# Performance work log

Hardware: AMD Instinct MI355X
Metric: run time of the kernel (lower is better)

The kernel has to match this reference:

```python
"""One post-norm DeepNorm hybrid decoder layer (DEPTH=1).

Residual stream h (BATCH, SEQ, D_MODEL) is the normalised input of every mixer.
Token-mixing sub-layer (parallel branches, Griffin-style gated merge):
  proj = h @ w_in -> [pool channels | SSD z | SSD xBC | SSD dt | 2 gate logits]
  branch A: causal multi-scale average pooling minus identity (windows 2/4/8/16
            on four channel groups, cumulative-sum form), per-group linear map,
            per-channel scale                                  -> D_MODEL wide
  branch B: Mamba-2 SSD (depthwise causal conv on x/B/C, grouped B/C, chunked
            scan, SiLU-gated RMSNorm), projected 2*D_MODEL -> D_MODEL
  merged = sigmoid(g_A) * y_A + sigmoid(g_B) * y_B ; mix = merged @ w_out
  h <- LayerNorm(alpha * h + mix)
Channel mixer: h <- LayerNorm(alpha * h + relu(h @ w_up)^2 @ w_down)
Input x: (BATCH, SEQ, D_MODEL) float32.  Output: (BATCH, SEQ, D_MODEL).
"""
import jax, jax.numpy as jnp
from jax import lax
import numpy as np

D_MODEL = 1024
BATCH = 32
SEQ = 2048
DEPTH = 1

POOL_WIDTH = D_MODEL
POOL_WINDOWS = (2, 4, 8, 16)
POOL_GROUPS = len(POOL_WINDOWS)
POOL_GROUP_WIDTH = POOL_WIDTH // POOL_GROUPS
SSD_EXPAND = 2
SSD_INNER = SSD_EXPAND * D_MODEL
SSD_HEAD_DIM = 64
SSD_HEADS = SSD_INNER // SSD_HEAD_DIM
SSD_GROUPS = 8
SSD_HEADS_PER_GROUP = SSD_HEADS // SSD_GROUPS
SSD_STATE = 128
SSD_CONV = 4
SSD_CHUNK = 256
SSD_CONV_DIM = SSD_INNER + 2 * SSD_GROUPS * SSD_STATE
SSD_NORM_GROUP = SSD_INNER // SSD_GROUPS
D_FF = 4 * D_MODEL
N_BRANCHES = 2
OFF_POOL = POOL_WIDTH
OFF_Z = OFF_POOL + SSD_INNER
OFF_XBC = OFF_Z + SSD_CONV_DIM
OFF_DT = OFF_XBC + SSD_HEADS
IN_PROJ_WIDTH = OFF_DT + N_BRANCHES * D_MODEL
DEEPNORM_ALPHA = (2.0 * DEPTH) ** 0.25
DEEPNORM_BETA = (8.0 * DEPTH) ** -0.25
LN_EPS = 1e-5
RMS_EPS = 1e-5


def layer_norm(x, g, b):
    xf = x.astype(jnp.float32)
    mu = jnp.mean(xf, axis=-1, keepdims=True)
    var = jnp.mean(jnp.square(xf - mu), axis=-1, keepdims=True)
    return ((xf - mu) * lax.rsqrt(var + LN_EPS) * g + b).astype(x.dtype)


def causal_multiscale_pool(u):
    """u (B,S,POOL_WIDTH) -> trailing-window mean minus token, (B,S,G,Cg) f32."""
    bsz, s, _ = u.shape
    uf = u.astype(jnp.float32).reshape(bsz, s, POOL_GROUPS, POOL_GROUP_WIDTH)
    cs = jnp.cumsum(uf, axis=1)
    pos = jnp.arange(1, s + 1, dtype=jnp.float32)
    outs = []
    for gi, w in enumerate(POOL_WINDOWS):
        csg = cs[:, :, gi]
        lag = jnp.pad(csg, ((0, 0), (w, 0), (0, 0)))[:, :s]
        cnt = jnp.minimum(pos, float(w))[None, :, None]
        outs.append((csg - lag) / cnt)
    pooled = jnp.stack(outs, axis=2)
    return pooled - uf


def causal_depthwise_conv(u, w, b):
    """u (B,S,C), w (K,C), b (C,): y_t = sum_k w_k * u_{t-K+1+k} + b."""
    k_width = w.shape[0]
    s = u.shape[1]
    up = jnp.pad(u, ((0, 0), (k_width - 1, 0), (0, 0)))
    y = up[:, 0:s] * w[0]
    for k in range(1, k_width):
        y = y + up[:, k:k + s] * w[k]
    return y + b


def segsum_exp(a):
    """a (..., T) -> L (..., T, T), L[i,j] = exp(sum_{j<k<=i} a_k) for i>=j else 0."""
    t = a.shape[-1]
    cs = jnp.cumsum(a, axis=-1)
    seg = cs[..., :, None] - cs[..., None, :]
    mask = jnp.tril(jnp.ones((t, t), dtype=bool))
    return jnp.exp(jnp.where(mask, seg, -jnp.inf))


def ssd_chunked(xdt, da, bm, cm):
    """Mamba-2 SSD over chunks.
    xdt (B,S,G,R,P) = x*dt ; da (B,S,G,R) = A*dt ; bm, cm (B,S,G,N).
    Returns y (B,S,G,R,P) with h_t = exp(da_t) h_{t-1} + B_t xdt_t^T, y_t = h_t C_t.
    """
    bsz, s = xdt.shape[:2]
    n_chunks = -(-s // SSD_CHUNK)
    pad = n_chunks * SSD_CHUNK - s

    def to_chunks(t):
        t = jnp.pad(t, ((0, 0), (0, pad)) + ((0, 0),) * (t.ndim - 2))
        return t.reshape((bsz, n_chunks, SSD_CHUNK) + t.shape[2:])

    xc, ac, bc, cc = to_chunks(xdt), to_chunks(da), to_chunks(bm), to_chunks(cm)
    a_cs = jnp.cumsum(ac, axis=2)
    lmat = segsum_exp(jnp.moveaxis(ac, 2, -1))
    cb = jnp.einsum('bclgn,bcsgn->bcgls', cc, bc)
    y_diag = jnp.einsum('bcgls,bcgrls,bcsgrp->bclgrp', cb, lmat, xc)
    decay_to_end = jnp.exp(a_cs[:, :, -1:] - a_cs)
    states = jnp.einsum('bclgn,bclgr,bclgrp->bcgrpn', bc, decay_to_end, xc)
    chunk_decay = jnp.exp(a_cs[:, :, -1])

    def step(h, inp):
        s_c, d_c = inp
        return d_c[..., None, None] * h + s_c, h

    h0 = jnp.zeros_like(states[:, 0])
    _, prev = lax.scan(step, h0, (jnp.moveaxis(states, 1, 0), jnp.moveaxis(chunk_decay, 1, 0)))
    prev = jnp.moveaxis(prev, 0, 1)
    y_off = jnp.einsum('bclgn,bcgrpn,bclgr->bclgrp', cc, prev, jnp.exp(a_cs))
    y = (y_diag + y_off).reshape((bsz, n_chunks * SSD_CHUNK) + xdt.shape[2:])
    return y[:, :s]


def hybrid_layer(h, w_in, b_gates, conv_w, conv_b, dt_bias, a_log, d_skip,
                 ssd_norm_w, w_ssd_proj, w_pool_group, pool_scale, w_out,
                 ln1_g, ln1_b, w_up, w_down, ln2_g, ln2_b):
    bsz, s, _ = h.shape
    proj = h @ w_in
    u_pool, z, xbc, dt_raw, gate_logits = jnp.split(
        proj, [OFF_POOL, OFF_Z, OFF_XBC, OFF_DT], axis=-1)
    gates = jax.nn.sigmoid((gate_logits + b_gates).astype(jnp.float32))
    gates = gates.reshape(bsz, s, N_BRANCHES, D_MODEL)

    pooled = causal_multiscale_pool(u_pool)
    y_pool = jnp.einsum('bsgc,gcd->bsgd', pooled, w_pool_group)
    y_pool = y_pool.reshape(bsz, s, POOL_WIDTH) * pool_scale

    xbc = jax.nn.silu(causal_depthwise_conv(xbc, conv_w, conv_b))
    xs, bm, cm = jnp.split(xbc, [SSD_INNER, SSD_INNER + SSD_GROUPS * SSD_STATE], axis=-1)
    xs = xs.astype(jnp.float32).reshape(bsz, s, SSD_GROUPS, SSD_HEADS_PER_GROUP, SSD_HEAD_DIM)
    bm = bm.astype(jnp.float32).reshape(bsz, s, SSD_GROUPS, SSD_STATE)
    cm = cm.astype(jnp.float32).reshape(bsz, s, SSD_GROUPS, SSD_STATE)
    dt = jax.nn.softplus(dt_raw.astype(jnp.float32) + dt_bias)
    dt = dt.reshape(bsz, s, SSD_GROUPS, SSD_HEADS_PER_GROUP)
    a = -jnp.exp(a_log.astype(jnp.float32)).reshape(SSD_GROUPS, SSD_HEADS_PER_GROUP)
    d = d_skip.astype(jnp.float32).reshape(SSD_GROUPS, SSD_HEADS_PER_GROUP)
    y = ssd_chunked(xs * dt[..., None], dt * a, bm, cm) + d[..., None] * xs
    y = y.reshape(bsz, s, SSD_INNER)
    yg = (y * jax.nn.silu(z.astype(jnp.float32))).reshape(bsz, s, SSD_GROUPS, SSD_NORM_GROUP)
    yg = yg * lax.rsqrt(jnp.mean(jnp.square(yg), axis=-1, keepdims=True) + RMS_EPS)
    yg = yg.reshape(bsz, s, SSD_INNER) * ssd_norm_w
    y_ssd = yg.astype(h.dtype) @ w_ssd_proj

    merged = gates[:, :, 0] * y_pool + gates[:, :, 1] * y_ssd
    mix = merged.astype(h.dtype) @ w_out
    h = layer_norm(DEEPNORM_ALPHA * h + mix, ln1_g, ln1_b)

    ff = jnp.square(jax.nn.relu(h @ w_up)) @ w_down
    h = layer_norm(DEEPNORM_ALPHA * h + ff, ln2_g, ln2_b)
    return h


def setup_inputs(seed: int = 0) -> dict:
    key = jax.random.key(seed)
    ks = jax.random.split(key, 20)
    nrm = lambda k, shape: jax.random.normal(k, shape, dtype=jnp.float32)
    x = nrm(ks[0], (BATCH, SEQ, D_MODEL))
    w_in = nrm(ks[1], (DEPTH, D_MODEL, IN_PROJ_WIDTH)) * D_MODEL ** -0.5
    b_gates = 0.1 * nrm(ks[2], (DEPTH, N_BRANCHES * D_MODEL))
    conv_w = nrm(ks[3], (DEPTH, SSD_CONV, SSD_CONV_DIM)) * SSD_CONV ** -0.5
    conv_b = 0.02 * nrm(ks[4], (DEPTH, SSD_CONV_DIM))
    dt0 = jnp.exp(jax.random.uniform(ks[5], (DEPTH, SSD_HEADS), dtype=jnp.float32,
                                     minval=np.log(1e-3), maxval=np.log(1e-1)))
    dt_bias = dt0 + jnp.log(-jnp.expm1(-dt0))
    a_log = jnp.log(jax.random.uniform(ks[6], (DEPTH, SSD_HEADS), dtype=jnp.float32,
                                       minval=1.0, maxval=16.0))
    d_skip = 1.0 + 0.1 * nrm(ks[7], (DEPTH, SSD_HEADS))
    ssd_norm_w = 1.0 + 0.02 * nrm(ks[8], (DEPTH, SSD_INNER))
    w_ssd_proj = nrm(ks[9], (DEPTH, SSD_INNER, D_MODEL)) * SSD_INNER ** -0.5
    w_pool_group = nrm(ks[10], (DEPTH, POOL_GROUPS, POOL_GROUP_WIDTH, POOL_GROUP_WIDTH)) * POOL_GROUP_WIDTH ** -0.5
    pool_scale = 1.0 + 0.02 * nrm(ks[11], (DEPTH, POOL_WIDTH))
    w_out = nrm(ks[12], (DEPTH, D_MODEL, D_MODEL)) * (D_MODEL ** -0.5 * DEEPNORM_BETA)
    ln1_g = 1.0 + 0.02 * nrm(ks[13], (DEPTH, D_MODEL))
    ln1_b = 0.02 * nrm(ks[14], (DEPTH, D_MODEL))
    w_up = nrm(ks[15], (DEPTH, D_MODEL, D_FF)) * D_MODEL ** -0.5
    w_down = nrm(ks[16], (DEPTH, D_FF, D_MODEL)) * (D_FF ** -0.5 * DEEPNORM_BETA)
    ln2_g = 1.0 + 0.02 * nrm(ks[17], (DEPTH, D_MODEL))
    ln2_b = 0.02 * nrm(ks[18], (DEPTH, D_MODEL))
    return {"x": x, "w_in": w_in, "b_gates": b_gates, "conv_w": conv_w, "conv_b": conv_b,
            "dt_bias": dt_bias, "a_log": a_log, "d_skip": d_skip, "ssd_norm_w": ssd_norm_w,
            "w_ssd_proj": w_ssd_proj, "w_pool_group": w_pool_group, "pool_scale": pool_scale,
            "w_out": w_out, "ln1_g": ln1_g, "ln1_b": ln1_b, "w_up": w_up, "w_down": w_down,
            "ln2_g": ln2_g, "ln2_b": ln2_b}


def reference(x, w_in, b_gates, conv_w, conv_b, dt_bias, a_log, d_skip, ssd_norm_w,
              w_ssd_proj, w_pool_group, pool_scale, w_out, ln1_g, ln1_b, w_up, w_down,
              ln2_g, ln2_b):
    h = x
    for layer in range(DEPTH):
        h = hybrid_layer(h, w_in[layer], b_gates[layer], conv_w[layer], conv_b[layer],
                         dt_bias[layer], a_log[layer], d_skip[layer], ssd_norm_w[layer],
                         w_ssd_proj[layer], w_pool_group[layer], pool_scale[layer],
                         w_out[layer], ln1_g[layer], ln1_b[layer], w_up[layer],
                         w_down[layer], ln2_g[layer], ln2_b[layer])
    return h
```

## Files before the change

kernel.hip:

```cpp
#include <hip/hip_runtime.h>
#include <hip/hip_cooperative_groups.h>
#include <cstdio>
namespace cg = cooperative_groups;

#define LAS __attribute__((address_space(3)))
typedef unsigned short bf16_t;
typedef short bf16x8 __attribute__((ext_vector_type(8)));
typedef float f32x4 __attribute__((ext_vector_type(4)));
typedef float f32x2 __attribute__((ext_vector_type(2)));
typedef unsigned u32x4 __attribute__((ext_vector_type(4)));
typedef unsigned u32x2 __attribute__((ext_vector_type(2)));

constexpr int T_TOK = 65536, SEQ = 2048, DM = 1024, DFF = 4096;
constexpr int N1 = 6400;
constexpr int N2 = 3072;
constexpr float ALPHA = 1.189207115002721f;
constexpr float LN_EPS = 1e-5f, RMS_EPS = 1e-5f;
constexpr size_t MiB = 1024ull * 1024ull;
constexpr size_t WS_RA = 0;
constexpr size_t WS_RB = 512 * MiB;
constexpr size_t WS_RC = 768 * MiB;
constexpr size_t WS_DT = 896 * MiB;
constexpr size_t WS_W  = 904 * MiB;
constexpr size_t WS_WIN1 = WS_W;
constexpr size_t WS_WIN2 = WS_WIN1 + (size_t)N1 * 1024 * 2;
constexpr size_t WS_WP   = WS_WIN2 + (size_t)N2 * 1024 * 2;
constexpr size_t WS_WSSD = WS_WP + (size_t)1024 * 256 * 2;
constexpr size_t WS_WOUT = WS_WSSD + (size_t)1024 * 2048 * 2;
constexpr size_t WS_WUP  = WS_WOUT + (size_t)1024 * 1024 * 2;
constexpr size_t WS_WDN  = WS_WUP + (size_t)4096 * 1024 * 2;
constexpr size_t WS_END  = WS_WDN + (size_t)4096 * 1024 * 2;
constexpr int LDS_BYTES = 160000;
constexpr int NPHASE = 11;

struct Params { const float* in[19]; float* out; unsigned char* ws; int ph_lo, ph_hi; };

__device__ __forceinline__ unsigned cvt_pk_bf16(float lo, float hi) { unsigned r; asm volatile("v_cvt_pk_bf16_f32 %0, %1, %2" : "=v"(r) : "v"(lo), "v"(hi)); return r; }
__device__ __forceinline__ float bf_lo(unsigned u) { return __uint_as_float(u << 16); }
__device__ __forceinline__ float bf_hi(unsigned u) { return __uint_as_float(u & 0xffff0000u); }
__device__ __forceinline__ float bf2f(bf16_t b) { return __uint_as_float(((unsigned)b) << 16); }
__device__ __forceinline__ float sigmoidf_(float v) { return __builtin_amdgcn_rcpf(1.0f + __expf(-v)); }
__device__ __forceinline__ float siluf_(float v) { return v * __builtin_amdgcn_rcpf(1.0f + __expf(-v)); }
__device__ __forceinline__ float softplusf_(float v) { return fmaxf(v, 0.f) + log1pf(__expf(-fabsf(v))); }
__device__ __forceinline__ u32x4 pack8(f32x4 a, f32x4 b) { u32x4 w; w.x = cvt_pk_bf16(a[0], a[1]); w.y = cvt_pk_bf16(a[2], a[3]); w.z = cvt_pk_bf16(b[0], b[1]); w.w = cvt_pk_bf16(b[2], b[3]); return w; }
__device__ __forceinline__ void unpack8(u32x4 w, f32x4& a, f32x4& b) { a = (f32x4){bf_lo(w.x), bf_hi(w.x), bf_lo(w.y), bf_hi(w.y)}; b = (f32x4){bf_lo(w.z), bf_hi(w.z), bf_lo(w.w), bf_hi(w.w)}; }

namespace pg8 {
constexpr int BM = 256, BK = 64, HALF = 128, HTB = HALF * BK * 2, STAGE_BYTES = 8 * HTB, NXCD = 8, WGM = 8;
__device__ __forceinline__ int lds_byte(int r, int c) { const int st = (r >> 4) * 2 + (c >> 5), rr = r & 15, cc = c & 31, ob = rr * 64 + cc * 2; return st * 1024 + (ob ^ (((ob >> 9) & 1) << 5)); }
__device__ __forceinline__ void stage_rc(int b, int& R, int& C) { const int st = b / 1024, sb = b % 1024, swz = sb ^ (((sb >> 9) & 1) << 5); R = (st >> 1) * 16 + swz / 64; C = (st & 1) * 32 + (swz % 64) / 2; }
__device__ __forceinline__ int perm32(int rho) { const int n = rho >> 4, i = rho & 15; return 8 * (i >> 2) + 4 * n + (i & 3); }
struct Unit { int pm, pn; };
struct Gemm { const bf16_t* A; const bf16_t* Bt; int M, N, K, lda, ldb, a_pn_bytes; };
struct StaticOrder {
    int nM, nN, nwg, G, c;
    __device__ void init(int M, int N, int G_, int c_) { nM = M / BM; nN = N / BM; nwg = nM * nN; G = G_; c = c_; }
    __device__ bool next(int i, Unit& u) const {
        const long L = (long)i * G + c; if (L >= nwg) return false;
        int wgid = (int)L; { const int q = nwg / NXCD, r = nwg % NXCD, xcd = wgid % NXCD, off = wgid / NXCD; wgid = (xcd < r ? xcd * (q + 1) : r * (q + 1) + (xcd - r) * q) + off; }
        const int nig = WGM * nN, gid = wgid / nig, fm = gid * WGM, gsz = (nM - fm) < WGM ? (nM - fm) : WGM;
        u.pm = fm + ((wgid % nig) % gsz); u.pn = (wgid % nig) / gsz; return true;
    }
};

template <int OFF> __device__ __forceinline__ void ds_rd128(bf16x8& dst, unsigned addr) { asm volatile("ds_read_b128 %0, %1 offset:%2" : "=v"(dst) : "v"(addr), "n"(OFF)); }
template <class Epi>
__device__ __forceinline__ void gemm_phase(LAS unsigned char* lds, const Gemm g, const StaticOrder& S, const Epi& E) {
    int tid_l = threadIdx.x; asm volatile("" : "+v"(tid_l));
    const int tid = tid_l, wid = __builtin_amdgcn_readfirstlane(tid >> 6), lane = tid & 63, wr = wid >> 2, wc = wid & 3, fr = lane & 15, fq = lane >> 4;
    const int K = g.K, nt = K / BK;
    unsigned voffA[2], voffB[2];
#pragma unroll
    for (int i = 0; i < 2; ++i) { int R, C; stage_rc(tid * 16 + i * 8192, R, C); const int Rb = Epi::PERM ? ((R & ~31) + perm32(R & 31)) : R;
        voffA[i] = (unsigned)(R * g.lda + C) * 2u; voffB[i] = (unsigned)(Rb * g.ldb + C) * 2u; }
    const size_t kstep = (size_t)(BK * 2);
    const size_t hsA = (size_t)HALF * g.lda * 2, hsB = (size_t)HALF * g.ldb * 2;
    const size_t tsA = 2 * hsA, tsB = 2 * hsB;
    const unsigned ldsw = (unsigned)wid * 1024u;
    const int aoff = lds_byte(wr * 64 + fr, fq * 8), boff = lds_byte(wc * 32 + fr, fq * 8);
    const unsigned aaddr = (unsigned)(unsigned long long)(lds + aoff), baddr = (unsigned)(unsigned long long)(lds + 4 * HTB + boff);
#define PG8_SA(b, h) (((b) * 2 + (h)) * HTB)
#define PG8_SB(b, h) ((4 + (b) * 2 + (h)) * HTB)
#define PG8_STAGE(bufoff, gbase, voff) do { _Pragma("unroll") for (int _i = 0; _i < 2; ++_i) \
        __builtin_amdgcn_global_load_lds((const unsigned*)((const char*)(gbase) + (voff)[_i]), (LAS unsigned*)(lds + (bufoff) + ldsw + _i * 8192), 16, 0, 0); } while (0)
#define PG8_LDA(dst, b, h) do { _Pragma("unroll") for (int m = 0; m < 4; ++m) _Pragma("unroll") for (int k = 0; k < 2; ++k) dst[m][k] = *(const LAS bf16x8*)(lds + PG8_SA(b, h) + aoff + m * 2048 + k * 1024); } while (0)
#define PG8_LDB(dst, b, h) do { _Pragma("unroll") for (int n = 0; n < 2; ++n) _Pragma("unroll") for (int k = 0; k < 2; ++k) dst[n][k] = *(const LAS bf16x8*)(lds + PG8_SB(b, h) + boff + n * 2048 + k * 1024); } while (0)
#define PG8_MMA(ai, bj, At, Bt) do { __builtin_amdgcn_s_setprio(1); _Pragma("unroll") for (int m = 0; m < 4; ++m) _Pragma("unroll") for (int n = 0; n < 2; ++n) _Pragma("unroll") for (int k = 0; k < 2; ++k) \
        acc[ai][bj][m][n] = __builtin_amdgcn_mfma_f32_16x16x32_bf16(Bt[n][k], At[m][k], acc[ai][bj][m][n], 0, 0, 0); __builtin_amdgcn_s_setprio(0); } while (0)
#define PG8_RDA(dst, b, h) do { ds_rd128<PG8_SA(b, h) + 0 * 2048>(dst[0][0], aaddr); ds_rd128<PG8_SA(b, h) + 1 * 2048>(dst[1][0], aaddr); ds_rd128<PG8_SA(b, h) + 2 * 2048>(dst[2][0], aaddr); ds_rd128<PG8_SA(b, h) + 3 * 2048>(dst[3][0], aaddr); \
        ds_rd128<PG8_SA(b, h) + 0 * 2048 + 1024>(dst[0][1], aaddr); ds_rd128<PG8_SA(b, h) + 1 * 2048 + 1024>(dst[1][1], aaddr); ds_rd128<PG8_SA(b, h) + 2 * 2048 + 1024>(dst[2][1], aaddr); ds_rd128<PG8_SA(b, h) + 3 * 2048 + 1024>(dst[3][1], aaddr); } while (0)
#define PG8_RDB(dst, b, h) do { ds_rd128<PG8_SA(b, h)>(dst[0][0], baddr); ds_rd128<PG8_SA(b, h) + 2048>(dst[1][0], baddr); ds_rd128<PG8_SA(b, h) + 1024>(dst[0][1], baddr); ds_rd128<PG8_SA(b, h) + 2048 + 1024>(dst[1][1], baddr); } while (0)
#define PG8_WAITA(n, F, k) asm volatile("s_waitcnt lgkmcnt(" #n ")" : "+v"(F[0][k]), "+v"(F[1][k]), "+v"(F[2][k]), "+v"(F[3][k]) :: "memory")
#define PG8_WAITB(n, F, k) asm volatile("s_waitcnt lgkmcnt(" #n ")" : "+v"(F[0][k]), "+v"(F[1][k]) :: "memory")
#define PG8_WAITAB(n, FA, FB) asm volatile("s_waitcnt lgkmcnt(" #n ")" : "+v"(FA[0][0]), "+v"(FA[1][0]), "+v"(FA[2][0]), "+v"(FA[3][0]), "+v"(FB[0][0]), "+v"(FB[1][0]), "+v"(FB[0][1]), "+v"(FB[1][1]) :: "memory")
#define PG8_MMAK(ai, bj, At, Bt, k) do { _Pragma("unroll") for (int m = 0; m < 4; ++m) _Pragma("unroll") for (int n = 0; n < 2; ++n) \
        acc[ai][bj][m][n] = __builtin_amdgcn_mfma_f32_16x16x32_bf16(Bt[n][k], At[m][k], acc[ai][bj][m][n], 0, 0, 0); } while (0)
#define PG8_PRIO(x) __builtin_amdgcn_s_setprio(x)
#define PG8_WAIT_V(n) asm volatile("s_waitcnt vmcnt(" #n ")" ::: "memory")
#define PG8_WAIT_L(n) asm volatile("s_waitcnt lgkmcnt(" #n ")" ::: "memory")
#define PG8_BAR __builtin_amdgcn_s_barrier()
#define PG8_SCHED __builtin_amdgcn_sched_barrier(0)
    Unit cur, nxt; int ui = 0;
    if (!S.next(0, cur)) return;
    f32x4 acc[2][2][4][2];
#pragma unroll
    for (int a = 0; a < 2; ++a)
#pragma unroll
        for (int b = 0; b < 2; ++b)
#pragma unroll
            for (int m = 0; m < 4; ++m)
#pragma unroll
                for (int n = 0; n < 2; ++n) acc[a][b][m][n] = (f32x4){0.f, 0.f, 0.f, 0.f};
    bf16x8 At[4][2], B0[2][2], B1[2][2];
    const char* cA = (const char*)g.A + (size_t)cur.pm * tsA + (size_t)cur.pn * g.a_pn_bytes; const char* cB = (const char*)g.Bt + (size_t)cur.pn * tsB;
    PG8_STAGE(PG8_SB(0, 0), cB, voffB); PG8_STAGE(PG8_SA(0, 0), cA, voffA); PG8_STAGE(PG8_SB(0, 1), cB + hsB, voffB); PG8_STAGE(PG8_SA(0, 1), cA + hsA, voffA);
    if (wr == 1) PG8_BAR;
    PG8_WAIT_V(4); PG8_BAR;
    PG8_STAGE(PG8_SB(1, 0), cB + kstep, voffB); PG8_STAGE(PG8_SA(1, 0), cA + kstep, voffA); PG8_STAGE(PG8_SB(1, 1), cB + hsB + kstep, voffB);
    PG8_WAIT_V(6); PG8_BAR;
    PG8_RDB(B0, 0, 0);
    for (;;) {
        const bool has_next = S.next(ui + 1, nxt);
        const char* nA = has_next ? (const char*)g.A + (size_t)nxt.pm * tsA + (size_t)nxt.pn * g.a_pn_bytes : cA; const char* nB = has_next ? (const char*)g.Bt + (size_t)nxt.pn * tsB : cB;
#pragma unroll 1
        for (int t = 0; t < nt; t += 2) {
            const bool last = (t == nt - 2);
            const char* a1 = cA + (size_t)(t + 1) * kstep;
            const char* a2 = last ? nA : cA + (size_t)(t + 2) * kstep; const char* b2 = last ? nB : cB + (size_t)(t + 2) * kstep;
            const char* a3 = a2 + kstep; const char* b3 = b2 + kstep;
            PG8_RDA(At, 0, 0); PG8_STAGE(PG8_SA(1, 1), a1 + hsA, voffA);
            PG8_WAIT_V(10); PG8_BAR; PG8_PRIO(1); PG8_WAITAB(4, At, B0); PG8_SCHED; PG8_MMAK(0, 0, At, B0, 0); PG8_SCHED; PG8_WAITA(0, At, 1); PG8_SCHED; PG8_MMAK(0, 0, At, B0, 1); PG8_PRIO(0); PG8_BAR; PG8_SCHED;
            PG8_RDB(B1, 0, 1); PG8_STAGE(PG8_SB(0, 0), b2, voffB);
            PG8_WAIT_V(10); PG8_BAR; PG8_PRIO(1); PG8_WAITB(2, B1, 0); PG8_SCHED; PG8_MMAK(0, 1, At, B1, 0); PG8_SCHED; PG8_WAITB(0, B1, 1); PG8_SCHED; PG8_MMAK(0, 1, At, B1, 1); PG8_PRIO(0); PG8_BAR; PG8_SCHED;
            PG8_RDA(At, 0, 1); PG8_STAGE(PG8_SA(0, 0), a2, voffA);
            PG8_WAIT_V(10); PG8_BAR; PG8_PRIO(1); PG8_WAITA(4, At, 0); PG8_SCHED; PG8_MMAK(1, 0, At, B0, 0); PG8_SCHED; PG8_WAITA(0, At, 1); PG8_SCHED; PG8_MMAK(1, 0, At, B0, 1); PG8_PRIO(0); PG8_BAR; PG8_SCHED;
            PG8_RDB(B0, 1, 0); PG8_STAGE(PG8_SB(0, 1), b2 + hsB, voffB);
            PG8_WAIT_V(10); PG8_BAR; PG8_MMA(1, 1, At, B1); PG8_BAR; PG8_SCHED;
            PG8_RDA(At, 1, 0); PG8_STAGE(PG8_SA(0, 1), a2 + hsA, voffA);
            PG8_WAIT_V(10); PG8_BAR; PG8_PRIO(1); PG8_WAITAB(4, At, B0); PG8_SCHED; PG8_MMAK(0, 0, At, B0, 0); PG8_SCHED; PG8_WAITA(0, At, 1); PG8_SCHED; PG8_MMAK(0, 0, At, B0, 1); PG8_PRIO(0); PG8_BAR; PG8_SCHED;
            PG8_RDB(B1, 1, 1); PG8_STAGE(PG8_SB(1, 0), b3, voffB);
            PG8_WAIT_V(10); PG8_BAR; PG8_PRIO(1); PG8_WAITB(2, B1, 0); PG8_SCHED; PG8_MMAK(0, 1, At, B1, 0); PG8_SCHED; PG8_WAITB(0, B1, 1); PG8_SCHED; PG8_MMAK(0, 1, At, B1, 1); PG8_PRIO(0); PG8_BAR; PG8_SCHED;
            PG8_RDA(At, 1, 1); PG8_STAGE(PG8_SA(1, 0), a3, voffA);
            PG8_WAIT_V(10); PG8_BAR; PG8_PRIO(1); PG8_WAITA(4, At, 0); PG8_SCHED; PG8_MMAK(1, 0, At, B0, 0); PG8_SCHED; PG8_WAITA(0, At, 1); PG8_SCHED; PG8_MMAK(1, 0, At, B0, 1); PG8_PRIO(0); PG8_BAR; PG8_SCHED;
            if (!last) PG8_RDB(B0, 0, 0);
            PG8_STAGE(PG8_SB(1, 1), b3 + hsB, voffB);
            PG8_WAIT_V(10); PG8_BAR; PG8_MMA(1, 1, At, B1); PG8_BAR; PG8_SCHED;
        }
        E(acc, cur, wr, wc, fr, fq);
        if (!has_next) break;
#pragma unroll
        for (int a = 0; a < 2; ++a)
#pragma unroll
            for (int b = 0; b < 2; ++b)
#pragma unroll
                for (int m = 0; m < 4; ++m)
#pragma unroll
                    for (int n = 0; n < 2; ++n) acc[a][b][m][n] = (f32x4){0.f, 0.f, 0.f, 0.f};
        cur = nxt; cA = nA; cB = nB; ++ui;
        PG8_RDB(B0, 0, 0);
    }
    PG8_WAIT_V(0);
    if (wr == 0) PG8_BAR;
    PG8_BAR;
#undef PG8_SA
#undef PG8_SB
#undef PG8_STAGE
#undef PG8_LDA
#undef PG8_LDB
#undef PG8_MMA
#undef PG8_MMAK
#undef PG8_RDA
#undef PG8_RDB
#undef PG8_WAITA
#undef PG8_WAITB
#undef PG8_WAITAB
#undef PG8_PRIO
#undef PG8_WAIT_V
#undef PG8_WAIT_L
#undef PG8_BAR
#undef PG8_SCHED
}

typedef const f32x4 (&AccRef)[2][2][4][2];

struct EpiG1 {
    static constexpr bool PERM = true;
    bf16_t* zs; bf16_t* xbc; float* dtb; const float* dt_bias;
    __device__ __forceinline__ void operator()(AccRef acc, const Unit& u, int wr, int wc, int fr, int fq) const {
        const int row0 = u.pm * BM + wr * 64 + fr, pn = u.pn;
        if (pn < 24) {
            const bool act = pn < 8;
            bf16_t* base = act ? zs : xbc; const int ld = act ? 2048 : 4096; const int colt = act ? pn * 256 : (pn - 8) * 256;
            const int col0 = colt + wc * 32 + 8 * fq;
#pragma unroll
            for (int ai = 0; ai < 2; ++ai)
#pragma unroll
                for (int m = 0; m < 4; ++m) { bf16_t* rowp = base + (size_t)(row0 + ai * HALF + m * 16) * ld + col0;
#pragma unroll
                    for (int bj = 0; bj < 2; ++bj) { f32x4 v0 = acc[ai][bj][m][0], v1 = acc[ai][bj][m][1];
                        if (act) {
#pragma unroll
                            for (int j = 0; j < 4; ++j) { v0[j] = siluf_(v0[j]); v1[j] = siluf_(v1[j]); } }
                        *(u32x4*)(rowp + bj * HALF) = pack8(v0, v1); } }
        } else if (wc == 0) {
            const int c0 = 8 * fq; const f32x4 b0 = *(const f32x4*)(dt_bias + c0), b1 = *(const f32x4*)(dt_bias + c0 + 4);
#pragma unroll
            for (int ai = 0; ai < 2; ++ai)
#pragma unroll
                for (int m = 0; m < 4; ++m) { float* rowp = dtb + (size_t)(row0 + ai * HALF + m * 16) * 32 + c0;
                    f32x4 v0 = acc[ai][0][m][0] + b0, v1 = acc[ai][0][m][1] + b1;
// ... 368 lines not shown
                bf16x8 hb[2];
#pragma unroll
                for (int pt = 0; pt < 2; ++pt) hb[pt] = __builtin_bit_cast(bf16x8, pack8(accH[2 * ks][pt], accH[2 * ks + 1][pt]));
#pragma unroll
                for (int lt = 0; lt < 4; ++lt) { const LAS unsigned char* cp = sm + O_CN + (16 * lt + c) * SN_STR + (32 * ks + 4 * q) * 2;
                    const u32x2 lo = *(const LAS u32x2*)cp, hi = *(const LAS u32x2*)(cp + 32);
                    const bf16x8 a = __builtin_bit_cast(bf16x8, (u32x4){lo.x, lo.y, hi.x, hi.y});
#pragma unroll
                    for (int pt = 0; pt < 2; ++pt) accY[lt][pt] = MFMA16(a, hb[pt], accY[lt][pt]); }
            }
#pragma unroll
            for (int lt = 0; lt < 4; ++lt) { const f32x4 e = *(const LAS f32x4*)(EA + r * 64 + 16 * lt + 4 * q);
#pragma unroll
                for (int pt = 0; pt < 2; ++pt) accY[lt][pt] *= e; }
            bf16x8 xf[2][2];
#pragma unroll
            for (int ks = 0; ks < 2; ++ks)
#pragma unroll
                for (int pt = 0; pt < 2; ++pt) xf[ks][pt] = *(const LAS bf16x8*)(sm + O_XT + (prow0 + 16 * pt) * SX_STR + (32 * ks + 8 * q) * 2);
#pragma unroll
            for (int lt = 0; lt < 4; ++lt)
#pragma unroll
                for (int ks = 0; ks < 2; ++ks) {
                    if (ks == 1 && lt < 2) continue;
                    const int l = 16 * lt + c; const float acl = ACS[r * 64 + l];
                    const LAS float* cbp = (const LAS float*)(sm + O_CB + l * SN_STR) + 32 * ks + 8 * q;
                    const f32x4 cb0 = *(const LAS f32x4*)cbp, cb1 = *(const LAS f32x4*)(cbp + 4);
                    const f32x4 as0 = *(const LAS f32x4*)(ACS + r * 64 + 32 * ks + 8 * q), as1 = *(const LAS f32x4*)(ACS + r * 64 + 32 * ks + 8 * q + 4);
                    const f32x4 d0 = *(const LAS f32x4*)(DTV + r * 64 + 32 * ks + 8 * q), d1 = *(const LAS f32x4*)(DTV + r * 64 + 32 * ks + 8 * q + 4);
                    f32x4 m0, m1;
#pragma unroll
                    for (int j = 0; j < 4; ++j) { const int s0 = 32 * ks + 8 * q + j, s1 = s0 + 4;
                        m0[j] = (s0 <= l) ? cb0[j] * __expf(acl - as0[j]) * d0[j] : 0.f;
                        m1[j] = (s1 <= l) ? cb1[j] * __expf(acl - as1[j]) * d1[j] : 0.f; }
                    const bf16x8 mf = __builtin_bit_cast(bf16x8, pack8(m0, m1));
#pragma unroll
                    for (int pt = 0; pt < 2; ++pt) accY[lt][pt] = MFMA16(mf, xf[ks][pt], accY[lt][pt]);
                }
#pragma unroll
            for (int lt = 0; lt < 4; ++lt) {
#pragma unroll
                for (int pt = 0; pt < 2; ++pt) { const int prow = prow0 + 16 * pt;
                    const f32x4 xv = unpack4(*(const LAS u32x2*)(sm + O_XT + prow * SX_STR + (16 * lt + 4 * q) * 2));
#pragma unroll
                    for (int rg = 0; rg < 4; ++rg) { const int l = 16 * lt + 4 * q + rg; const float zv = bf2f(*(const LAS bf16_t*)(sm + O_ZT + l * SZ_STR + prow * 2));
                        accY[lt][pt][rg] = (accY[lt][pt][rg] + d_r * xv[rg]) * zv; } }
                f32x4 sv;
#pragma unroll
                for (int rg = 0; rg < 4; ++rg) sv[rg] = row16_sum(accY[lt][0][rg] * accY[lt][0][rg] + accY[lt][1][rg] * accY[lt][1][rg]);
                if (c == 0) *(LAS f32x4*)(SSQ + w * 64 + 16 * lt + 4 * q) = sv;
            }
            {
                const float dec = __expf(ACS[r * 64 + 63]);
#pragma unroll
                for (int nt = 0; nt < 8; ++nt)
#pragma unroll
                    for (int pt = 0; pt < 2; ++pt) accH[nt][pt] *= dec;
                bf16x8 xw[2][2];
#pragma unroll
                for (int ks = 0; ks < 2; ++ks) { const f32x4 w0 = *(const LAS f32x4*)(WG + r * 64 + 32 * ks + 8 * q), w1 = *(const LAS f32x4*)(WG + r * 64 + 32 * ks + 8 * q + 4);
#pragma unroll
                    for (int pt = 0; pt < 2; ++pt) { f32x4 a, bq; unpack8(__builtin_bit_cast(u32x4, xf[ks][pt]), a, bq); xw[ks][pt] = __builtin_bit_cast(bf16x8, pack8(a * w0, bq * w1)); } }
#pragma unroll
                for (int nt = 0; nt < 8; ++nt)
#pragma unroll
                    for (int ks = 0; ks < 2; ++ks) { const bf16x8 bfr = *(const LAS bf16x8*)(sm + O_BT + (16 * nt + c) * SX_STR + (32 * ks + 8 * q) * 2);
#pragma unroll
                        for (int pt = 0; pt < 2; ++pt) accH[nt][pt] = MFMA16(bfr, xw[ks][pt], accH[nt][pt]); }
            }
            SSD_ISSUE(sub + 1 < SEQ / 64 ? sub + 1 : sub);
            __syncthreads();
            { float s = 0.f;
#pragma unroll
              for (int k = 0; k < 8; ++k) s += SSQ[k * 64 + lane];
              LAS float* RSW = (LAS float*)(sm + O_RSW) + w * 64;
              RSW[lane] = rsqrtf(s * (1.0f / 256.0f) + RMS_EPS);
#pragma unroll
              for (int lt = 0; lt < 4; ++lt) { const f32x4 rs = *(const LAS f32x4*)(RSW + 16 * lt + 4 * q);
#pragma unroll
                for (int pt = 0; pt < 2; ++pt) { const float nw = pt ? nw1 : nw0;
#pragma unroll
                    for (int rg = 0; rg < 4; ++rg) { const int l = 16 * lt + 4 * q + rg;
                        *(LAS bf16_t*)(sm + O_ZT + l * SZ_STR + (prow0 + 16 * pt) * 2) = (bf16_t)(cvt_pk_bf16(accY[lt][pt][rg] * rs[rg] * nw, 0.f) & 0xffffu); } } }
#pragma unroll
              for (int k = 0; k < 4; ++k) { const int row = (lane >> 2) + 16 * k, pc = lane & 3;
                *(u32x4*)(zy + (t0 + row) * 2048 + g * 256 + r * 64 + ph * 32 + pc * 8) = *(const LAS u32x4*)(sm + O_ZT + row * SZ_STR + (r * 64 + ph * 32 + pc * 8) * 2); }
            }
        }
    }
}

template <int W, int RUN = 16>
__device__ __forceinline__ void pool_task(const bf16_t* __restrict__ colp, bf16_t* __restrict__ outp, int t0, int s0) {
    constexpr int H = W - 1;
    u32x4 rw[RUN + H];
#pragma unroll
    for (int j = 0; j < RUN + H; ++j) { int tt = t0 - H + j; tt = tt < 0 ? 0 : tt; rw[j] = *(const u32x4*)(colp + (size_t)tt * 1024); }
    f32x4 S0 = {0.f, 0.f, 0.f, 0.f}, S1 = {0.f, 0.f, 0.f, 0.f};
#pragma unroll
    for (int j = 1; j <= H; ++j) { f32x4 a, b; unpack8(rw[H - j], a, b); const bool ok = (s0 - j >= 0); S0 += ok ? a : (f32x4){0.f, 0.f, 0.f, 0.f}; S1 += ok ? b : (f32x4){0.f, 0.f, 0.f, 0.f}; }
#pragma unroll
    for (int tt = 0; tt < RUN; ++tt) { const int s = s0 + tt;
        f32x4 a, b; unpack8(rw[H + tt], a, b); S0 += a; S1 += b;
        const float inv = 1.0f / (float)(s + 1 < W ? s + 1 : W);
        *(u32x4*)(outp + (size_t)(t0 + tt) * 1024) = pack8(S0 * inv - a, S1 * inv - b);
        f32x4 c, d; unpack8(rw[tt], c, d);
        if (s - W + 1 >= 0) { S0 -= c; S1 -= d; } }
}
__device__ __forceinline__ void pool_tile(const Params& p, int pm, int g) {
    const bf16_t* up = (const bf16_t*)(p.ws + WS_RA); bf16_t* pooled = (bf16_t*)(p.ws + WS_RA + 384 * MiB);
    int tl = threadIdx.x; asm volatile("" : "+v"(tl));
    const int vec = g * 32 + (tl & 31), run = tl >> 5;
    const int t0 = pm * 256 + run * 16, s0 = t0 & (SEQ - 1);
    const bf16_t* colp = up + vec * 8; bf16_t* outp = pooled + vec * 8;
    if (g == 0) pool_task<2>(colp, outp, t0, s0); else if (g == 1) pool_task<4>(colp, outp, t0, s0);
    else if (g == 2) pool_task<8>(colp, outp, t0, s0); else { pool_task<16, 8>(colp, outp, t0, s0); pool_task<16, 8>(colp, outp, t0 + 8, s0 + 8); }
}

template <bool OUT_BF16>
__device__ void phase_ln(const bf16_t* __restrict__ src, void* __restrict__ dst, const float* __restrict__ gam, const float* __restrict__ bet) {
    const int lane = threadIdx.x & 63, wv = threadIdx.x >> 6;
    f32x4 gv[4], bv[4];
#pragma unroll
    for (int i = 0; i < 2; ++i) { gv[2 * i] = *(const f32x4*)(gam + lane * 8 + 512 * i); gv[2 * i + 1] = *(const f32x4*)(gam + lane * 8 + 512 * i + 4);
        bv[2 * i] = *(const f32x4*)(bet + lane * 8 + 512 * i); bv[2 * i + 1] = *(const f32x4*)(bet + lane * 8 + 512 * i + 4); }
    for (int row0 = (blockIdx.x * 8 + wv) * 4; row0 < T_TOK; row0 += gridDim.x * 8 * 4) {
        u32x4 rw[4][2];
#pragma unroll
        for (int rr = 0; rr < 4; ++rr)
#pragma unroll
            for (int i = 0; i < 2; ++i) rw[rr][i] = *(const u32x4*)(src + (size_t)(row0 + rr) * DM + lane * 8 + 512 * i);
#pragma unroll
        for (int rr = 0; rr < 4; ++rr) {
            f32x4 v[4]; unpack8(rw[rr][0], v[0], v[1]); unpack8(rw[rr][1], v[2], v[3]);
            float s = 0.f;
#pragma unroll
            for (int i = 0; i < 4; ++i) s += (v[i][0] + v[i][1]) + (v[i][2] + v[i][3]);
#pragma unroll
            for (int o = 32; o >= 1; o >>= 1) s += __shfl_xor(s, o);
            const float mu = s * (1.0f / 1024.0f); float q = 0.f;
#pragma unroll
            for (int i = 0; i < 4; ++i) { v[i] -= mu; q += (v[i][0] * v[i][0] + v[i][1] * v[i][1]) + (v[i][2] * v[i][2] + v[i][3] * v[i][3]); }
#pragma unroll
            for (int o = 32; o >= 1; o >>= 1) q += __shfl_xor(q, o);
            const float rstd = rsqrtf(q * (1.0f / 1024.0f) + LN_EPS);
#pragma unroll
            for (int i = 0; i < 2; ++i) { const f32x4 o0 = v[2 * i] * rstd * gv[2 * i] + bv[2 * i], o1 = v[2 * i + 1] * rstd * gv[2 * i + 1] + bv[2 * i + 1];
                if (OUT_BF16) *(u32x4*)((bf16_t*)dst + (size_t)(row0 + rr) * DM + lane * 8 + 512 * i) = pack8(o0, o1);
                else { float* op = (float*)dst + (size_t)(row0 + rr) * DM + lane * 8 + 512 * i; *(f32x4*)op = o0; *(f32x4*)(op + 4) = o1; } }
        }
    }
}

__global__ void __launch_bounds__(512, 2) mega(Params p) {
    extern __shared__ __attribute__((aligned(16))) unsigned char lds_raw[];
    LAS unsigned char* lds = (LAS unsigned char*)lds_raw;
    cg::grid_group grid = cg::this_grid();
    unsigned char* ws = p.ws;
    const int G = gridDim.x, c = blockIdx.x;
#ifndef PHMASK
#define PHMASK 0x7ff
#endif
#define IN(k) (((PHMASK >> (k)) & 1) && p.ph_lo <= (k) && (k) < p.ph_hi)
#define SEAM(k) do { if (IN(k) && IN((k) + 1)) grid.sync(); } while (0)
    if (IN(0)) phase0(p, lds_raw);
    SEAM(0);
    if (IN(1)) {
        pg8::Gemm g{(const bf16_t*)(ws + WS_RC), (const bf16_t*)(ws + WS_WIN1), T_TOK, N1, 1024, 1024, 1024, 0};
        pg8::StaticOrder S; S.init(T_TOK, N1, G, c);
        pg8::EpiG1 E{(bf16_t*)(ws + WS_RB), (bf16_t*)(ws + WS_RA), (float*)(ws + WS_DT), p.in[5]};
        pg8::gemm_phase<pg8::EpiG1>(lds, g, S, E);
    }
    SEAM(1);
    #ifdef SSD_SIMPLE
    if (IN(2)) phase_ssd_simple(p, lds_raw);
#else
    if (IN(2)) phase_ssd(p, lds);
#endif
    SEAM(2);
    if (IN(3)) {
        pg8::Gemm g{(const bf16_t*)(ws + WS_RC), (const bf16_t*)(ws + WS_WIN2), T_TOK, N2, 1024, 1024, 1024, 0};
        pg8::StaticOrder S; S.init(T_TOK, N2, G, c);
        pg8::EpiG2 E{(bf16_t*)(ws + WS_RA), (bf16_t*)(ws + WS_RA + 128 * MiB), p.in[2]};
        pg8::gemm_phase<pg8::EpiG2>(lds, g, S, E);
    }
    SEAM(3);
    if (IN(5)) {
        bf16_t* merged = (bf16_t*)(ws + WS_RC); const bf16_t* gates = (const bf16_t*)(ws + WS_RA + 128 * MiB);
        pg8::StaticOrder S; S.init(T_TOK, 1024, G, c);
        const pg8::Gemm gp{(const bf16_t*)(ws + WS_RA + 384 * MiB), (const bf16_t*)(ws + WS_WP), T_TOK, 1024, 256, 1024, 256, 512};
        const pg8::Gemm gs{(const bf16_t*)(ws + WS_RB), (const bf16_t*)(ws + WS_WSSD), T_TOK, 1024, 2048, 2048, 2048, 0};
        if ((c & 1) == 0) {
            { pg8::Unit u; for (int i = 0; S.next(i, u); ++i) pool_tile(p, u.pm, u.pn); }
            __syncthreads();
            { pg8::EpiPool<true> E{merged, gates}; pg8::gemm_phase<pg8::EpiPool<true>>(lds, gp, S, E); }
            { pg8::EpiSsd<false> E{merged, gates}; pg8::gemm_phase<pg8::EpiSsd<false>>(lds, gs, S, E); }
        } else {
            { pg8::EpiSsd<true> E{merged, gates}; pg8::gemm_phase<pg8::EpiSsd<true>>(lds, gs, S, E); }
            { pg8::Unit u; for (int i = 0; S.next(i, u); ++i) pool_tile(p, u.pm, u.pn); }
            __syncthreads();
            { pg8::EpiPool<false> E{merged, gates}; pg8::gemm_phase<pg8::EpiPool<false>>(lds, gp, S, E); }
        }
    }
    SEAM(5);
    if (IN(6)) {
        pg8::Gemm g{(const bf16_t*)(ws + WS_RC), (const bf16_t*)(ws + WS_WOUT), T_TOK, 1024, 1024, 1024, 1024, 0};
        pg8::StaticOrder S; S.init(T_TOK, 1024, G, c);
        pg8::EpiOut E{p.in[0], (bf16_t*)(ws + WS_RB)};
        pg8::gemm_phase<pg8::EpiOut>(lds, g, S, E);
    }
    SEAM(6);
    if (IN(7)) phase_ln<true>((const bf16_t*)(ws + WS_RB), (void*)(ws + WS_RC), p.in[13], p.in[14]);
    SEAM(7);
    if (IN(8)) {
        pg8::Gemm g{(const bf16_t*)(ws + WS_RC), (const bf16_t*)(ws + WS_WUP), T_TOK, DFF, 1024, 1024, 1024, 0};
        pg8::StaticOrder S; S.init(T_TOK, DFF, G, c);
        pg8::EpiUp E{(bf16_t*)(ws + WS_RA)};
        pg8::gemm_phase<pg8::EpiUp>(lds, g, S, E);
    }
    SEAM(8);
    if (IN(9)) {
        pg8::Gemm g{(const bf16_t*)(ws + WS_RA), (const bf16_t*)(ws + WS_WDN), T_TOK, 1024, DFF, DFF, DFF, 0};
        pg8::StaticOrder S; S.init(T_TOK, 1024, G, c);
        pg8::EpiDown E{(const bf16_t*)(ws + WS_RC), (bf16_t*)(ws + WS_RB)};
        pg8::gemm_phase<pg8::EpiDown>(lds, g, S, E);
    }
    SEAM(9);
    if (IN(10)) phase_ln<false>((const bf16_t*)(ws + WS_RB), (void*)p.out, p.in[17], p.in[18]);
#undef IN
#undef SEAM
}

#ifndef DUPMASK
#define DUPMASK 0
#endif
#ifndef ONE_LAUNCH
#define ONE_LAUNCH 1
#endif
extern "C" void kernel_launch(void* const* d_in, const int* in_sizes, int n_in, void* d_out, int out_size, void* d_ws, size_t ws_size, hipStream_t stream) {
    static int grid = 0;
    if (grid == 0) {
        if (n_in != 19 || ws_size < WS_END) { fprintf(stderr, "kernel_launch: need 19 inputs and >= %zu bytes of workspace; got %d, %zu\n", (size_t)WS_END, n_in, ws_size); grid = -1; return; }
        int dev = 0, cus = 0, per_cu = 0;
        hipGetDevice(&dev); hipDeviceGetAttribute(&cus, hipDeviceAttributeMultiprocessorCount, dev);
        if (hipFuncSetAttribute((const void*)mega, hipFuncAttributeMaxDynamicSharedMemorySize, LDS_BYTES) != hipSuccess) { fprintf(stderr, "kernel_launch: hipFuncSetAttribute failed\n"); grid = -1; return; }
        if (hipOccupancyMaxActiveBlocksPerMultiprocessor(&per_cu, (const void*)mega, 512, LDS_BYTES) != hipSuccess || per_cu < 1) { fprintf(stderr, "kernel_launch: occupancy query says %d\n", per_cu); per_cu = 1; }
        (void)hipGetLastError();
        grid = cus;
    }
    if (grid < 0) return;
    Params p{};
    for (int i = 0; i < 19; ++i) p.in[i] = (const float*)d_in[i];
    p.out = (float*)d_out; p.ws = (unsigned char*)d_ws;
#if ONE_LAUNCH
    p.ph_lo = 0; p.ph_hi = NPHASE;
    void* args[] = {&p};
    hipError_t e = hipLaunchCooperativeKernel((const void*)mega, dim3(grid), dim3(512), args, LDS_BYTES, stream);
    if (e != hipSuccess) fprintf(stderr, "cooperative launch failed: %s (grid %d)\n", hipGetErrorString(e), grid);
#else
    for (int ph = 0; ph < NPHASE; ++ph) { p.ph_lo = ph; p.ph_hi = ph + 1;
        for (int rep = 0; rep < (((DUPMASK >> ph) & 1) ? 2 : 1); ++rep) hipLaunchKernelGGL(mega, dim3(grid), dim3(512), LDS_BYTES, stream, p); }
#endif
}
```

Measured before the change: 3.531 ms.

## Fuse first LayerNorm into out-projection phase via row-panel ownership

The out-projection GEMM now uses an owner scheduling mode in which each workgroup computes every N tile of its own 256-row panels. Right after its GEMM, the same workgroup LayerNorms those rows in place into the next buffer. This removes the separate LN phase and one grid-wide barrier. The cost is losing the XCD-aware swizzled tile order. Depending on grid size, it may also leave some workgroups idle during the GEMM, since there are only 256 row panels.

```diff
diff --git a/kernel.hip b/kernel.hip
--- a/kernel.hip
+++ b/kernel.hip
@@ -53,9 +53,10 @@
 struct Unit { int pm, pn; };
 struct Gemm { const bf16_t* A; const bf16_t* Bt; int M, N, K, lda, ldb, a_pn_bytes; };
 struct StaticOrder {
-    int nM, nN, nwg, G, c;
-    __device__ void init(int M, int N, int G_, int c_) { nM = M / BM; nN = N / BM; nwg = nM * nN; G = G_; c = c_; }
+    int nM, nN, nwg, G, c, owner;
+    __device__ void init(int M, int N, int G_, int c_, int owner_ = 0) { nM = M / BM; nN = N / BM; nwg = nM * nN; G = G_; c = c_; owner = owner_; }
     __device__ bool next(int i, Unit& u) const {
+        if (owner) { const int pm = c + (i / nN) * G; if (pm >= nM) return false; u.pm = pm; u.pn = i % nN; return true; }
         const long L = (long)i * G + c; if (L >= nwg) return false;
         int wgid = (int)L; { const int q = nwg / NXCD, r = nwg % NXCD, xcd = wgid % NXCD, off = wgid / NXCD; wgid = (xcd < r ? xcd * (q + 1) : r * (q + 1) + (xcd - r) * q) + off; }
         const int nig = WGM * nN, gid = wgid / nig, fm = gid * WGM, gsz = (nM - fm) < WGM ? (nM - fm) : WGM;
@@ -730,6 +731,40 @@
     }
 }
 
+__device__ __forceinline__ void ln_panel_bf16(const bf16_t* __restrict__ src, bf16_t* __restrict__ dst, const float* __restrict__ gam, const float* __restrict__ bet, int r0) {
+    int tl = threadIdx.x; asm volatile("" : "+v"(tl));
+    const int lane = tl & 63, wv = tl >> 6;
+    f32x4 gv[4], bv[4];
+#pragma unroll
+    for (int i = 0; i < 2; ++i) { gv[2 * i] = *(const f32x4*)(gam + lane * 8 + 512 * i); gv[2 * i + 1] = *(const f32x4*)(gam + lane * 8 + 512 * i + 4);
+        bv[2 * i] = *(const f32x4*)(bet + lane * 8 + 512 * i); bv[2 * i + 1] = *(const f32x4*)(bet + lane * 8 + 512 * i + 4); }
+#pragma unroll 1
+    for (int k = 0; k < 8; ++k) { const int row0 = r0 + wv * 32 + k * 4;
+        u32x4 rw[4][2];
+#pragma unroll
+        for (int rr = 0; rr < 4; ++rr)
+#pragma unroll
+            for (int i = 0; i < 2; ++i) rw[rr][i] = *(const u32x4*)(src + (size_t)(row0 + rr) * DM + lane * 8 + 512 * i);
+#pragma unroll
+        for (int rr = 0; rr < 4; ++rr) {
+            f32x4 v[4]; unpack8(rw[rr][0], v[0], v[1]); unpack8(rw[rr][1], v[2], v[3]);
+            float sm = 0.f;
+#pragma unroll
+            for (int i = 0; i < 4; ++i) sm += (v[i][0] + v[i][1]) + (v[i][2] + v[i][3]);
+#pragma unroll
+            for (int o = 32; o >= 1; o >>= 1) sm += __shfl_xor(sm, o);
+            const float mu = sm * (1.0f / 1024.0f); float q = 0.f;
+#pragma unroll
+            for (int i = 0; i < 4; ++i) { v[i] -= mu; q += (v[i][0] * v[i][0] + v[i][1] * v[i][1]) + (v[i][2] * v[i][2] + v[i][3] * v[i][3]); }
+#pragma unroll
+            for (int o = 32; o >= 1; o >>= 1) q += __shfl_xor(q, o);
+            const float rstd = rsqrtf(q * (1.0f / 1024.0f) + LN_EPS);
+#pragma unroll
+            for (int i = 0; i < 2; ++i) *(u32x4*)(dst + (size_t)(row0 + rr) * DM + lane * 8 + 512 * i) = pack8(v[2 * i] * rstd * gv[2 * i] + bv[2 * i], v[2 * i + 1] * rstd * gv[2 * i + 1] + bv[2 * i + 1]);
+        }
+    }
+}
+
 __global__ void __launch_bounds__(512, 2) mega(Params p) {
     extern __shared__ __attribute__((aligned(16))) unsigned char lds_raw[];
     LAS unsigned char* lds = (LAS unsigned char*)lds_raw;
@@ -783,13 +818,13 @@
     SEAM(5);
     if (IN(6)) {
         pg8::Gemm g{(const bf16_t*)(ws + WS_RC), (const bf16_t*)(ws + WS_WOUT), T_TOK, 1024, 1024, 1024, 1024, 0};
-        pg8::StaticOrder S; S.init(T_TOK, 1024, G, c);
+        pg8::StaticOrder S; S.init(T_TOK, 1024, G, c, 1);
         pg8::EpiOut E{p.in[0], (bf16_t*)(ws + WS_RB)};
         pg8::gemm_phase<pg8::EpiOut>(lds, g, S, E);
+        __syncthreads();
+        for (int pm = c; pm < T_TOK / 256; pm += G) ln_panel_bf16((const bf16_t*)(ws + WS_RB), (bf16_t*)(ws + WS_RC), p.in[13], p.in[14], pm * 256);
     }
     SEAM(6);
-    if (IN(7)) phase_ln<true>((const bf16_t*)(ws + WS_RB), (void*)(ws + WS_RC), p.in[13], p.in[14]);
-    SEAM(7);
     if (IN(8)) {
         pg8::Gemm g{(const bf16_t*)(ws + WS_RC), (const bf16_t*)(ws + WS_WUP), T_TOK, DFF, 1024, 1024, 1024, 0};
         pg8::StaticOrder S; S.init(T_TOK, DFF, G, c);
```

After: 3.494 ms. Within noise of the previous version (-1.0%).
